# Performance work log

Hardware: AMD Instinct MI355X
Metric: run time of the kernel (lower is better)

## Reference

```python
"""Hybrid decoder trunk: parallel head groups (Hymba-style) of stick-breaking attention and differential attention.

Each layer is one pre-RMSNorm mixer sub-layer. A single combined input projection produces the
q/k/v/gate columns of both head groups. The stick-breaking group has no positional encoding. The
differential group uses partial rotary on the first quarter of each q/k head dim. Each group's
output is multiplied by its own SiLU gate path, the groups are concatenated and passed through one
output projection, then added to the residual. A per-layer input embedding p[i] is then projected to
D_MODEL, gated by a sigmoid of the normalised residual, and added. A final RMSNorm closes the trunk.

Inputs:  x (BATCH, SEQ, D_MODEL) f32, p (DEPTH, BATCH, SEQ, 256) f32, plus weights.
Output:  (BATCH, SEQ, D_MODEL).
"""
import math
import jax, jax.numpy as jnp
from jax import lax
import numpy as np

D_MODEL = 2048
BATCH = 8
SEQ = 2048
DEPTH = 1

D_MIX = D_MODEL
SB_HEADS = 8
SB_HEAD_DIM = 128
SB_WIDTH = SB_HEADS * SB_HEAD_DIM
DF_HEADS = 8
DF_QK_DIM = 64
DF_V_DIM = 2 * DF_QK_DIM
DF_WIDTH = DF_HEADS * DF_V_DIM
ROPE_DIM = DF_QK_DIM // 4
ROPE_THETA = 500000.0
PLE_DIM = 256
Q_BLOCK = 128
NORM_EPS = 1e-6
SUBLN_EPS = 1e-5
LAMBDA_STD = 0.1
IN_SIZES = (SB_WIDTH, SB_WIDTH, SB_WIDTH, SB_WIDTH,
            DF_HEADS * 2 * DF_QK_DIM, DF_HEADS * 2 * DF_QK_DIM,
            DF_WIDTH, DF_WIDTH)
IN_COLS = sum(IN_SIZES)


def rmsnorm(x, g, eps=NORM_EPS):
    xf = x.astype(jnp.float32)
    y = xf * lax.rsqrt(jnp.mean(xf * xf, axis=-1, keepdims=True) + eps)
    return (y * g.astype(jnp.float32)).astype(x.dtype)


def partial_rope(x, pos):
    half = ROPE_DIM // 2
    inv_freq = ROPE_THETA ** (-jnp.arange(0, ROPE_DIM, 2, dtype=jnp.float32) / ROPE_DIM)
    ang = pos.astype(jnp.float32)[:, None] * inv_freq[None, :]
    cos = jnp.cos(ang)[:, None, None, :].astype(x.dtype)
    sin = jnp.sin(ang)[:, None, None, :].astype(x.dtype)
    x1 = x[..., :half]
    x2 = x[..., half:ROPE_DIM]
    rot = jnp.concatenate([x1 * cos - x2 * sin, x2 * cos + x1 * sin], axis=-1)
    return jnp.concatenate([rot, x[..., ROPE_DIM:]], axis=-1)


def stick_breaking_attention(q, k, v):
    """q, k, v: (B, S, H, D). A[t,s] = beta_ts * prod_{s<j<t}(1-beta_tj), s<t only."""
    B, S, H, Dh = q.shape
    nb = S // Q_BLOCK
    scale = Dh ** -0.5
    kpos = jnp.arange(S)
    qb = q.reshape(B, nb, Q_BLOCK, H, Dh).transpose(1, 0, 2, 3, 4)

    def block(args):
        qi, bi = args
        z = jnp.einsum('bqhd,bkhd->bhqk', qi, k).astype(jnp.float32) * scale
        qpos = bi * Q_BLOCK + jnp.arange(Q_BLOCK)
        mask = kpos[None, :] < qpos[:, None]
        log_not_beta = jnp.where(mask, -jax.nn.softplus(z), 0.0)
        later = lax.cumsum(log_not_beta, axis=3, reverse=True) - log_not_beta
        w = jnp.where(mask, jnp.exp(jax.nn.log_sigmoid(z) + later), 0.0)
        return jnp.einsum('bhqk,bkhd->bqhd', w.astype(v.dtype), v)

    out = lax.map(block, (qb, jnp.arange(nb)))
    return out.transpose(1, 0, 2, 3, 4).reshape(B, S, H, Dh)


def differential_attention(q, k, v, lam):
    """q, k: (B, S, H, 2, dq); v: (B, S, H, dv). (softmax1 - lam*softmax2) @ v, causal."""
    B, S, H, _, dq = q.shape
    nb = S // Q_BLOCK
    scale = dq ** -0.5
    kpos = jnp.arange(S)
    qb = q.reshape(B, nb, Q_BLOCK, H, 2, dq).transpose(1, 0, 2, 3, 4, 5)

    def block(args):
        qi, bi = args
        s = jnp.einsum('bqhcd,bkhcd->bhcqk', qi, k).astype(jnp.float32) * scale
        qpos = bi * Q_BLOCK + jnp.arange(Q_BLOCK)
        mask = kpos[None, :] <= qpos[:, None]
        pr = jax.nn.softmax(jnp.where(mask, s, -jnp.inf), axis=-1)
        a = pr[:, :, 0] - lam * pr[:, :, 1]
        return jnp.einsum('bhqk,bkhd->bqhd', a.astype(v.dtype), v)

    out = lax.map(block, (qb, jnp.arange(nb)))
    return out.transpose(1, 0, 2, 3, 4).reshape(B, S, H, v.shape[-1])


def setup_inputs(seed: int = 0) -> dict:
    key = jax.random.key(seed)
    ks = jax.random.split(key, 16)
    f32 = jnp.float32
    nrm = lambda k, shape, scale: jax.random.normal(k, shape, f32) * scale
    return {
        "x": nrm(ks[0], (BATCH, SEQ, D_MODEL), 1.0),
        "p": nrm(ks[1], (DEPTH, BATCH, SEQ, PLE_DIM), 1.0),
        "norm_mix_g": 1.0 + nrm(ks[2], (DEPTH, D_MODEL), 0.02),
        "w_in": nrm(ks[3], (DEPTH, D_MODEL, IN_COLS), D_MODEL ** -0.5),
        "lambda_q1": nrm(ks[4], (DEPTH, DF_QK_DIM), LAMBDA_STD),
        "lambda_k1": nrm(ks[5], (DEPTH, DF_QK_DIM), LAMBDA_STD),
        "lambda_q2": nrm(ks[6], (DEPTH, DF_QK_DIM), LAMBDA_STD),
        "lambda_k2": nrm(ks[7], (DEPTH, DF_QK_DIM), LAMBDA_STD),
        "subln_g": 1.0 + nrm(ks[8], (DEPTH, DF_V_DIM), 0.02),
        "w_out": nrm(ks[9], (DEPTH, D_MIX, D_MODEL), D_MIX ** -0.5),
        "norm_ple_g": 1.0 + nrm(ks[10], (DEPTH, D_MODEL), 0.02),
        "w_ple_gate": nrm(ks[11], (DEPTH, D_MODEL, D_MODEL), D_MODEL ** -0.5),
        "w_ple_proj": nrm(ks[12], (DEPTH, PLE_DIM, D_MODEL), PLE_DIM ** -0.5),
        "norm_final_g": 1.0 + nrm(ks[13], (D_MODEL,), 0.02),
    }


def reference(x, p, norm_mix_g, w_in, lambda_q1, lambda_k1, lambda_q2, lambda_k2, subln_g,
              w_out, norm_ple_g, w_ple_gate, w_ple_proj, norm_final_g):
    B, S, _ = x.shape
    pos = jnp.arange(S)
    split_at = [int(v) for v in np.cumsum(IN_SIZES)[:-1]]
    h = x
    for i in range(DEPTH):
        lambda_init = 0.8 - 0.6 * math.exp(-0.3 * i)
        hn = rmsnorm(h, norm_mix_g[i])
        proj = hn @ w_in[i]
        sb_q, sb_k, sb_v, sb_g, df_q, df_k, df_v, df_g = jnp.split(proj, split_at, axis=-1)

        sb_shape = (B, S, SB_HEADS, SB_HEAD_DIM)
        sb_out = stick_breaking_attention(sb_q.reshape(sb_shape), sb_k.reshape(sb_shape),
                                          sb_v.reshape(sb_shape)).reshape(B, S, SB_WIDTH)

        qk_shape = (B, S, DF_HEADS, 2, DF_QK_DIM)
        dq = partial_rope(df_q.reshape(qk_shape), pos)
        dk = partial_rope(df_k.reshape(qk_shape), pos)
        lam = (jnp.exp(jnp.sum(lambda_q1[i] * lambda_k1[i]).astype(jnp.float32))
               - jnp.exp(jnp.sum(lambda_q2[i] * lambda_k2[i]).astype(jnp.float32))
               + lambda_init)
        df_out = differential_attention(dq, dk, df_v.reshape(B, S, DF_HEADS, DF_V_DIM), lam)
        df_out = rmsnorm(df_out, subln_g[i], SUBLN_EPS) * (1.0 - lambda_init)
        df_out = df_out.reshape(B, S, DF_WIDTH)

        mixed = jnp.concatenate([sb_out * jax.nn.silu(sb_g), df_out * jax.nn.silu(df_g)], axis=-1)
        h = h + mixed @ w_out[i]

        gate = jax.nn.sigmoid(rmsnorm(h, norm_ple_g[i]) @ w_ple_gate[i])
        h = h + gate * (p[i] @ w_ple_proj[i])
    return rmsnorm(h, norm_final_g)
```

## Files before the change

### kernel.hip

```cpp
#include <hip/hip_runtime.h>
#include <hip/hip_cooperative_groups.h>
#include <cstdio>
#include <cstdint>
namespace cg = cooperative_groups;
__device__ __forceinline__ int opaque_tid() { int t = (int)threadIdx.x; asm volatile("" : "+v"(t)); return t; }
#ifndef PROBE_DUP
#define PROBE_DUP 0
#endif
namespace pg8 {
#define PG8_LAS __attribute__((address_space(3)))
typedef unsigned short bf16_t;
typedef short bf16x8 __attribute__((ext_vector_type(8)));
typedef float f32x4 __attribute__((ext_vector_type(4)));
typedef unsigned u32x4 __attribute__((ext_vector_type(4)));
constexpr int BM = 256, BK = 64, HALF = 128, HTB = HALF * BK * 2  , STAGE_BYTES = 8 * HTB, NXCD = 8, WGM = 8;

__host__ __device__ __forceinline__ int lds_byte(int r, int c) { const int st = (r >> 4) * 2 + (c >> 5), rr = r & 15, cc = c & 31, ob = rr * 64 + cc * 2; return st * 1024 + (ob ^ (((ob >> 9) & 1) << 5)); }
__host__ __device__ __forceinline__ void stage_rc(int b, int& R, int& C) { const int st = b / 1024, sb = b % 1024, swz = sb ^ (((sb >> 9) & 1) << 5); R = (st >> 1) * 16 + swz / 64; C = (st & 1) * 32 + (swz % 64) / 2; }
__host__ __device__ __forceinline__ int perm32(int rho) { const int n = rho >> 4, i = rho & 15; return 8 * (i >> 2) + 4 * n + (i & 3); }

struct Unit { int pm, pn; };
struct Gemm { const bf16_t* A; const bf16_t* Bt; int M, N, K; };

struct StaticOrder {
// ... 129 lines not shown
#undef PG8_BAR
#undef PG8_SCHED
}
}
#define LAS __attribute__((address_space(3)))
typedef unsigned short bf16_t;
typedef short bf16x8 __attribute__((ext_vector_type(8)));
typedef float f32x4 __attribute__((ext_vector_type(4)));
typedef float f32x2 __attribute__((ext_vector_type(2)));
typedef float f32x16 __attribute__((ext_vector_type(16)));
typedef unsigned u32x4 __attribute__((ext_vector_type(4)));
typedef unsigned u32x2 __attribute__((ext_vector_type(2)));

constexpr int NTOK = 16384, DM = 2048, SEQ = 2048, NBATCH = 8, PLE = 256;
constexpr int NPROJ = 6144;
constexpr int PQ_SB = 0, PK_SB = 1024, PG_SB = 2048, PQ_DF = 3072, PK_DF = 4096, PG_DF = 5120;
constexpr float LOG2E = 1.4426950408889634f;
constexpr float SBQ_SCALE = 0.08838834764831845f * LOG2E;
constexpr float DFQ_SCALE = 0.125f * LOG2E;
constexpr float NORM_EPS = 1e-6f, SUBLN_EPS = 1e-5f;
constexpr float LAMBDA_INIT = 0.2f;

constexpr size_t MiB = 1u << 20;
constexpr size_t WS_CTL = 0;
constexpr size_t CTL_SS2 = 0, CTL_SS3 = 65536, CTL_LAM = 131072, CTL_ROPE = 262144, CTL_BAR = 524288, CTL_BAR_BYTES = 16384;
constexpr size_t WS_WIN = 2 * MiB, WS_WOUT = 34 * MiB, WS_WGATE = 42 * MiB, WS_WPROJ = 50 * MiB, WS_PB = 52 * MiB;
constexpr size_t WS_XN = 64 * MiB, WS_MIXED = 64 * MiB;
constexpr size_t WS_PROJ = 128 * MiB, WS_VT = 320 * MiB, WS_KIMG = 384 * MiB, WS_END = 448 * MiB;
constexpr size_t WS_HB = 128 * MiB, WS_PLE = 192 * MiB;
constexpr size_t WS_H2B = 64 * MiB;

constexpr int LDS_BYTES = 131072 + 1024;

__device__ __forceinline__ unsigned cvt_pk(float lo, float hi) { unsigned r; asm volatile("v_cvt_pk_bf16_f32 %0, %1, %2" : "=v"(r) : "v"(lo), "v"(hi)); return r; }
__device__ __forceinline__ float bf_lo(unsigned w) { return __uint_as_float(w << 16); }
__device__ __forceinline__ float bf_hi(unsigned w) { return __uint_as_float(w & 0xffff0000u); }
__device__ __forceinline__ float wave_sum(float v) {
#pragma unroll
    for (int o = 1; o < 64; o <<= 1) v += __shfl_xor(v, o);
    return v;
}
__device__ __forceinline__ float fast_exp2(float x) { return __builtin_amdgcn_exp2f(x); }
__device__ __forceinline__ float fast_log2(float x) { return __builtin_amdgcn_logf(x); }
__device__ __forceinline__ float silu_f(float x) { return x * __builtin_amdgcn_rcpf(1.f + fast_exp2(-x * LOG2E)); }
__device__ __forceinline__ float sigmoid_f(float x) { return __builtin_amdgcn_rcpf(1.f + fast_exp2(-x * LOG2E)); }

namespace pg8 {
struct EpiBf16 {
    static constexpr bool PERM = true, AFTER_DRAIN = false;
    bf16_t* O; int ldc;
    __device__ __forceinline__ void operator()(const f32x4 (&acc)[2][2][4][2], const Unit& u, int wr, int wc, int fr, int fq) const {
        const int row0 = u.pm * BM + wr * 64 + fr; const int col0 = u.pn * BM + wc * 32 + 8 * fq;
#pragma unroll
        for (int ai = 0; ai < 2; ++ai)
#pragma unroll
            for (int m = 0; m < 4; ++m) { bf16_t* rowp = O + (size_t)(row0 + ai * HALF + m * 16) * ldc + col0;
#pragma unroll
                for (int bj = 0; bj < 2; ++bj) { const f32x4 v0 = acc[ai][bj][m][0], v1 = acc[ai][bj][m][1];
                    u32x4 w; w.x = cvt_pk_bf16(v0[0], v0[1]); w.y = cvt_pk_bf16(v0[2], v0[3]); w.z = cvt_pk_bf16(v1[0], v1[1]); w.w = cvt_pk_bf16(v1[2], v1[3]);
                    *(u32x4*)(rowp + bj * HALF) = w; } }
    }
};
struct EpiProj {
    static constexpr bool PERM = true, AFTER_DRAIN = false;
    bf16_t* O; const float* rope; bf16_t* KI;
    __device__ __forceinline__ void operator()(const f32x4 (&acc)[2][2][4][2], const Unit& u, int wr, int wc, int fr, int fq) const {
        const int row0 = u.pm * BM + wr * 64 + fr; const int col0 = u.pn * BM + wc * 32 + 8 * fq;
// ... 15 lines not shown
                        f32x4 a, b;
                        a[0] = v0[0] * cs0[0] - v0[1] * cs0[1]; a[1] = v0[1] * cs0[0] + v0[0] * cs0[1];
                        a[2] = v0[2] * cs0[2] - v0[3] * cs0[3]; a[3] = v0[3] * cs0[2] + v0[2] * cs0[3];
                        b[0] = v1[0] * cs1[0] - v1[1] * cs1[1]; b[1] = v1[1] * cs1[0] + v1[0] * cs1[1];
                        b[2] = v1[2] * cs1[2] - v1[3] * cs1[3]; b[3] = v1[3] * cs1[2] + v1[2] * cs1[3];
                        v0 = a; v1 = b; }
                    if (dosilu) {
#pragma unroll
                        for (int j = 0; j < 4; ++j) { v0[j] = silu_f(v0[j]); v1[j] = silu_f(v1[j]); } }
                    v0 = v0 * sc; v1 = v1 * sc;
                    u32x4 w; w.x = cvt_pk_bf16(v0[0], v0[1]); w.y = cvt_pk_bf16(v0[2], v0[3]); w.z = cvt_pk_bf16(v1[0], v1[1]); w.w = cvt_pk_bf16(v1[2], v1[3]);
                    *(u32x4*)(rowp + ((kind == 1 || kind == 4) ? bj * SEQ * 128 : bj * HALF)) = w; } }
    }
};
struct EpiVt {
    static constexpr bool PERM = true, AFTER_DRAIN = false;
    bf16_t* O;
    __device__ __forceinline__ void operator()(const f32x4 (&acc)[2][2][4][2], const Unit& u, int wr, int wc, int fr, int fq) const {
        const int row0 = u.pm * BM + wr * 64 + fr; const int col0 = u.pn * BM + wc * 32 + 8 * fq;
        const int p0 = (fq & 1) ? 4 : 0, p1 = (fq & 1) ? 12 : 8;
#pragma unroll
        for (int ai = 0; ai < 2; ++ai)
#pragma unroll
            for (int m = 0; m < 4; ++m) { const int row = row0 + ai * HALF + m * 16; const int gh = row >> 7, d = row & 127;
#pragma unroll
                for (int bj = 0; bj < 2; ++bj) { const int col = col0 + bj * HALF; const int b = col >> 11, sq = col & (SEQ - 1);
                    bf16_t* tp = O + ((size_t)((((gh >> 3) * 8 + b) * 8 + (gh & 7)) * 32 + (sq >> 6)) * 128 + d) * 64 + (sq & 48);
                    const f32x4 v0 = acc[ai][bj][m][0], v1 = acc[ai][bj][m][1];
                    u32x2 w0, w1; w0.x = cvt_pk_bf16(v0[0], v0[1]); w0.y = cvt_pk_bf16(v0[2], v0[3]); w1.x = cvt_pk_bf16(v1[0], v1[1]); w1.y = cvt_pk_bf16(v1[2], v1[3]);
                    *(u32x2*)(tp + p0) = w0; *(u32x2*)(tp + p1) = w1; } }
    }
};
struct EpiRes {
    static constexpr bool PERM = false, AFTER_DRAIN = false;
    const float* x; bf16_t* hb; float* ss;
    __device__ __forceinline__ void operator()(const f32x4 (&acc)[2][2][4][2], const Unit& u, int wr, int wc, int fr, int fq) const {
        const int row0 = u.pm * BM + wr * 64 + fr; const int col0 = u.pn * BM + wc * 32 + 4 * fq;
#pragma unroll
        for (int ai = 0; ai < 2; ++ai)
#pragma unroll
            for (int m = 0; m < 4; ++m) { const int row = row0 + ai * HALF + m * 16; const size_t off = (size_t)row * DM + col0; float q = 0.f;
#pragma unroll
                for (int bj = 0; bj < 2; ++bj)
#pragma unroll
                    for (int n = 0; n < 2; ++n) { const size_t o2 = off + bj * HALF + n * 16; const f32x4 hv = *(const f32x4*)(x + o2) + acc[ai][bj][m][n];
                        u32x2 w; w.x = cvt_pk_bf16(hv[0], hv[1]); w.y = cvt_pk_bf16(hv[2], hv[3]); *(u32x2*)(hb + o2) = w;
                        q += (hv[0] * hv[0] + hv[1] * hv[1]) + (hv[2] * hv[2] + hv[3] * hv[3]); }
                q += __shfl_xor(q, 16); q += __shfl_xor(q, 32);
                if (fq == 0) atomicAdd(ss + row, q); }
    }
};
struct EpiGate {
    static constexpr bool PERM = false, AFTER_DRAIN = false;
    const bf16_t* hb; bf16_t* h2b; const bf16_t* ple; const float* ss2; float* ss3;
    __device__ __forceinline__ void operator()(const f32x4 (&acc)[2][2][4][2], const Unit& u, int wr, int wc, int fr, int fq) const {
        const int row0 = u.pm * BM + wr * 64 + fr; const int col0 = u.pn * BM + wc * 32 + 4 * fq;
#pragma unroll
        for (int ai = 0; ai < 2; ++ai)
#pragma unroll
            for (int m = 0; m < 4; ++m) { const int row = row0 + ai * HALF + m * 16; const size_t off = (size_t)row * DM + col0; float q = 0.f;
                const float rstd = rsqrtf(ss2[row] * (1.f / DM) + NORM_EPS);
#pragma unroll
                for (int bj = 0; bj < 2; ++bj)
#pragma unroll
                    for (int n = 0; n < 2; ++n) { const size_t o2 = off + bj * HALF + n * 16; const u32x2 hw = *(const u32x2*)(hb + o2); const f32x4 hv = {bf_lo(hw.x), bf_hi(hw.x), bf_lo(hw.y), bf_hi(hw.y)}; const u32x2 pw = *(const u32x2*)(ple + o2);
                        const f32x4 a = acc[ai][bj][m][n] * rstd; f32x4 h2;
                        h2[0] = hv[0] + sigmoid_f(a[0]) * bf_lo(pw.x); h2[1] = hv[1] + sigmoid_f(a[1]) * bf_hi(pw.x);
                        h2[2] = hv[2] + sigmoid_f(a[2]) * bf_lo(pw.y); h2[3] = hv[3] + sigmoid_f(a[3]) * bf_hi(pw.y);
                        u32x2 w2; w2.x = cvt_pk_bf16(h2[0], h2[1]); w2.y = cvt_pk_bf16(h2[2], h2[3]); *(u32x2*)(h2b + o2) = w2;
                        q += (h2[0] * h2[0] + h2[1] * h2[1]) + (h2[2] * h2[2] + h2[3] * h2[3]); }
                q += __shfl_xor(q, 16); q += __shfl_xor(q, 32);
                if (fq == 0) atomicAdd(ss3 + row, q); }
    }
};
}
namespace att {
constexpr int KP = 272, VP = 144, KT_BYTES = 64 * KP, VT_BYTES = 128 * VP, BUF_BYTES = KT_BYTES + VT_BYTES;
constexpr int FLAG_OFF = 2 * BUF_BYTES;
constexpr int XP = 132;
constexpr float R_DONE = 152.0f;

template <bool MASK>
__device__ __forceinline__ void sb_block(const f32x16& sv, int kbase, int tq, int h, float& R, bf16x8 (&pf)[2]) {
    float c[16];
#pragma unroll
    for (int i = 0; i < 16; ++i) {
        const float z = sv[i];
        const float spv = fmaxf(z, 0.f) + fast_log2(1.f + fast_exp2(-fabsf(z)));
        c[i] = (!MASK || (kbase + 8 * (i >> 2) + (i & 3) < tq)) ? spv : 0.f;
    }
    float T[4], OT[4], pr[4], suf[4];
#pragma unroll
    for (int g = 0; g < 4; ++g) { c[4 * g + 2] += c[4 * g + 3]; c[4 * g + 1] += c[4 * g + 2]; c[4 * g] += c[4 * g + 1]; T[g] = c[4 * g]; }
#pragma unroll
    for (int g = 0; g < 4; ++g) { OT[g] = __shfl_xor(T[g], 32); pr[g] = T[g] + OT[g]; }
    suf[3] = 0.f; suf[2] = pr[3]; suf[1] = suf[2] + pr[2]; suf[0] = suf[1] + pr[1];
    float w[16];
#pragma unroll
    for (int g = 0; g < 4; ++g) { const float off = R + suf[g] + (h == 0 ? OT[g] : 0.f);
#pragma unroll
        for (int j = 0; j < 4; ++j) { const int i = 4 * g + j; const float e = fast_exp2(sv[i] - (off + c[i])); w[i] = (!MASK || (kbase + 8 * (i >> 2) + (i & 3) < tq)) ? e : 0.f; } }
    R += suf[0] + pr[0];
#pragma unroll
// ... 125 lines not shown
            }
            if (MODE == 1) {
                __builtin_amdgcn_sched_barrier(0);
#pragma unroll
                for (int d = 2; d < 4; ++d)
#pragma unroll
                    for (int kb = 0; kb < 2; ++kb)
#pragma unroll
                        for (int sp = 0; sp < 2; ++sp) vf[d][kb][sp] = *(const LAS bf16x8*)(lds + bo + vfrag + d * 32 * VP + (32 * kb + 16 * sp) * 2);
                __builtin_amdgcn_sched_barrier(0);
            }
#pragma unroll
            for (int d = 0; d < 4; ++d)
#pragma unroll
                for (int kb = 0; kb < 2; ++kb)
#pragma unroll
                    for (int sp = 0; sp < 2; ++sp) {
                        const bf16x8 a = (MODE == 1) ? vf[d][kb][sp] : *(const LAS bf16x8*)(lds + bo + vfrag + d * 32 * VP + (32 * kb + 16 * sp) * 2);
                        o[d] = __builtin_amdgcn_mfma_f32_32x32x16_bf16(a, pf[kb][sp], o[d], 0, 0, 0);
                    }
        }
        if (t > 0) ATT_STORE((cur ^ 1) * BUF_BYTES);
        if (MODE == 0) { if (lane == 0) flags[(it & 1) * 8 + wid] = wdone ? 1 : 0; }
        __syncthreads();
        if (t == 0) break;
        if (MODE == 0) { int alld = 1;
#pragma unroll
            for (int w2 = 0; w2 < 8; ++w2) alld &= flags[(it & 1) * 8 + w2];
            if (alld) break; }
        cur ^= 1;
    }
#undef ATT_LOAD
#undef ATT_STORE
    const size_t tok = tokbase + tq;
    if (MODE == 0) {
        const bf16_t* gp = PROJ + tok * NPROJ + PG_SB + hh * 128 + 4 * h;
        bf16_t* op = MIXED + tok * DM + hh * 128 + 4 * h;
#pragma unroll
        for (int d = 0; d < 4; ++d)
#pragma unroll
            for (int g = 0; g < 4; ++g) { const u32x2 gw = *(const u32x2*)(gp + 32 * d + 8 * g);
                u32x2 ow; ow.x = cvt_pk(o[d][4 * g] * bf_lo(gw.x), o[d][4 * g + 1] * bf_hi(gw.x)); ow.y = cvt_pk(o[d][4 * g + 2] * bf_lo(gw.y), o[d][4 * g + 3] * bf_hi(gw.y));
                *(u32x2*)(op + 32 * d + 8 * g) = ow; }
    } else {
        const float lt = l_run + __shfl_xor(l_run, 32);
        const float inv = 1.f / lt;
        LAS float* xq = (LAS float*)lds + (qg * 32 + r) * XP + 4 * h;
        if (role == 1) {
            const float f = inv * lam;
#pragma unroll
            for (int d = 0; d < 4; ++d)
#pragma unroll
                for (int g = 0; g < 4; ++g) *(LAS f32x4*)(xq + 32 * d + 8 * g) = (f32x4){o[d][4 * g] * f, o[d][4 * g + 1] * f, o[d][4 * g + 2] * f, o[d][4 * g + 3] * f};
        }
        __syncthreads();
        if (role == 0) {
            float q = 0.f;
#pragma unroll
            for (int d = 0; d < 4; ++d)
#pragma unroll
                for (int g = 0; g < 4; ++g) { const f32x4 x2 = *(const LAS f32x4*)(xq + 32 * d + 8 * g);
#pragma unroll
                    for (int j = 0; j < 4; ++j) { const float v = o[d][4 * g + j] * inv - x2[j]; o[d][4 * g + j] = v; q += v * v; } }
            q += __shfl_xor(q, 32);
            const float rs = rsqrtf(q * (1.f / 128.f) + SUBLN_EPS) * (1.f - LAMBDA_INIT);
            const bf16_t* gp = PROJ + tok * NPROJ + PG_DF + hh * 128 + 4 * h;
            bf16_t* op = MIXED + tok * DM + 1024 + hh * 128 + 4 * h;
            const float* sg = subln_g + 4 * h;
#pragma unroll
            for (int d = 0; d < 4; ++d)
#pragma unroll
                for (int g = 0; g < 4; ++g) { const u32x2 gw = *(const u32x2*)(gp + 32 * d + 8 * g); const f32x4 sv = *(const f32x4*)(sg + 32 * d + 8 * g);
                    u32x2 ow; ow.x = cvt_pk(o[d][4 * g] * rs * sv[0] * bf_lo(gw.x), o[d][4 * g + 1] * rs * sv[1] * bf_hi(gw.x));
                    ow.y = cvt_pk(o[d][4 * g + 2] * rs * sv[2] * bf_lo(gw.y), o[d][4 * g + 3] * rs * sv[3] * bf_hi(gw.y));
                    *(u32x2*)(op + 32 * d + 8 * g) = ow; }
        }
    }
}
}
#define XB_TMO      128
#define XB_XCNT(j)  (256  + 64 * (j))
#define XB_XSUB(j)  (1280 + 64 * (j))
#define XB_XGEN(j)  (2304 + 64 * (j))
#define XB_TOP      3328
#define XB_TOPGEN   3392
#define XCD_BAR_WORDS 3456
#define XB_SPIN_CAP (1u << 18)

__device__ __forceinline__ unsigned xb_ld(unsigned* p)              { return __hip_atomic_load(p, __ATOMIC_RELAXED, __HIP_MEMORY_SCOPE_AGENT); }
__device__ __forceinline__ unsigned xb_add(unsigned* p, unsigned v) { return __hip_atomic_fetch_add(p, v, __ATOMIC_RELAXED, __HIP_MEMORY_SCOPE_AGENT); }
__device__ __forceinline__ unsigned xb_xcc_id() { return (unsigned)__builtin_amdgcn_s_getreg((3 << 11) | 20) & 0xFu; }
#define XB_SPIN(cond, bar) do { unsigned _sp = 0; while (cond) { __builtin_amdgcn_s_sleep(1); \
    if ((++_sp & 255u) == 0u) { if (xb_ld(&(bar)[XB_TMO])) break; if (_sp > XB_SPIN_CAP) { atomicAdd(&(bar)[XB_TMO], 1u); break; } } } } while (0)

struct XcdBarrier {
    unsigned* bar; unsigned x;
    volatile LAS unsigned* st;
};

__device__ __forceinline__ XcdBarrier xcd_barrier_post(unsigned* bar, volatile LAS unsigned* st) {
    XcdBarrier b; b.bar = bar; b.x = xb_xcc_id(); b.st = st;
    if (threadIdx.x == 0) (void)xb_add(&bar[XB_XCNT(b.x)], 1u);
    return b;
}
__device__ __forceinline__ void xcd_barrier_complete(unsigned* bar, unsigned x, unsigned& nloc, unsigned& nx) {
    const unsigned G = gridDim.x * gridDim.y * gridDim.z;
    unsigned sum, cnt, mine, sp = 0u;
    for (;;) {
// ... 132 lines not shown
            f32x4 gv[8], va[8], vb[8];
            { const f32x4* gr = (const f32x4*)a.in[2] + lane;
#pragma unroll
              for (int j = 0; j < 8; ++j) gv[j] = gr[64 * j]; }
            int m = gw;
            if (m < NTOK) rms_load(x + (size_t)m * DM, va, lane);
            for (; m < NTOK; m += 2 * NGW) {
                const int m1 = m + NGW, m2 = m + 2 * NGW;
                if (m1 < NTOK) rms_load(x + (size_t)m1 * DM, vb, lane);
                rms_finish(va, gv, XN + (size_t)m * DM, lane);
                if (m2 < NTOK) rms_load(x + (size_t)m2 * DM, va, lane);
                if (m1 < NTOK) rms_finish(vb, gv, XN + (size_t)m1 * DM, lane);
            }
        }
        for (int i = gt; i < NTOK * PLE / 8; i += NGT) { const f32x4 v0 = ((const f32x4*)a.in[1])[2 * i], v1 = ((const f32x4*)a.in[1])[2 * i + 1];
            u32x4 w; w.x = cvt_pk(v0[0], v0[1]); w.y = cvt_pk(v0[2], v0[3]); w.z = cvt_pk(v1[0], v1[1]); w.w = cvt_pk(v1[2], v1[3]); ((u32x4*)PB)[i] = w; }
    }
    xcd_barrier(xb);
    for (int rep_ = 0; rep_ < ((PROBE_DUP & 2) ? 2 : 1); ++rep_) {
        if (rep_) __syncthreads();
        { pg8::Gemm g{XN, WIN, NTOK, NPROJ, DM}; pg8::StaticOrder S; S.init(NTOK, NPROJ, G, bx); pg8::EpiProj E{PROJ, rope, KIMG};
          pg8::gemm_phase<pg8::EpiProj, pg8::StaticOrder, true, true>(lds, g, S, E); }
        __syncthreads();
        { pg8::Gemm g{WIN + (size_t)NPROJ * DM, XN, 2048, NTOK, DM}; pg8::StaticOrder S; S.init(2048, NTOK, G, bx); pg8::EpiVt E{VT};
          pg8::gemm_phase<pg8::EpiVt, pg8::StaticOrder, true, true>(lds, g, S, E); }
    }
    xcd_barrier(xb);
    for (int rep_ = 0; rep_ < ((PROBE_DUP & 4) ? 2 : 1); ++rep_) {
        const float lam = lamp[0];
        for (int su = vcu; su < 256; su += G) {
            const int grp = su >> 4, j = su & 15;
#pragma unroll 1
            for (int k = 0; k < 4; ++k) { const int bh = 4 * grp + k; const int qb = (k & 1) ? 15 - j : j;
                att::attn_unit<1>(lds, PROJ, KIMG, VT, MIXED, bh >> 3, bh & 7, qb, lam, a.in[8]); }
        }
#pragma unroll 1
        for (int u = vcu; u < 512; u += G) att::attn_unit<0>(lds, PROJ, KIMG, VT, MIXED, (u >> 3) >> 3, (u >> 3) & 7, u & 7, lam, a.in[8]);
    }
    xcd_barrier(xb);
    {
        __syncthreads();
        { pg8::Gemm g{MIXED, WOUT, NTOK, DM, DM}; pg8::StaticOrder S; S.init(NTOK, DM, G, bx); pg8::EpiRes E{x, HB, ss2};
          pg8::gemm_phase<pg8::EpiRes, pg8::StaticOrder, true, true>(lds, g, S, E); }
        __syncthreads();
        { pg8::Gemm g{PB, WPROJ, NTOK, DM, PLE}; pg8::StaticOrder S; S.init(NTOK, DM, G, bx); pg8::EpiBf16 E{PLEB, DM};
          pg8::gemm_phase<pg8::EpiBf16, pg8::StaticOrder, true, true>(lds, g, S, E); }
    }
    xcd_barrier(xb);
    {
        pg8::Gemm g{HB, WGATE, NTOK, DM, DM}; pg8::StaticOrder S; S.init(NTOK, DM, G, bx); pg8::EpiGate E{HB, H2B, PLEB, ss2, ss3};
        pg8::gemm_phase<pg8::EpiGate, pg8::StaticOrder, true, true>(lds, g, S, E);
    }
    xcd_barrier(xb);
    {
        const int tid5 = opaque_tid(), lane = tid5 & 63, wave = __builtin_amdgcn_readfirstlane(tid5 >> 6);
        const int gw = bx * 8 + wave, NGW = G * 8; const f32x4* gr = (const f32x4*)a.in[13];
        for (int m = gw; m < NTOK; m += NGW) { const float rstd = rsqrtf(ss3[m] * (1.f / DM) + NORM_EPS); f32x4* orow = (f32x4*)(out + (size_t)m * DM); const u32x4* hrow = (const u32x4*)(H2B + (size_t)m * DM);
#pragma unroll
            for (int j = 0; j < 4; ++j) { const int c = lane + 64 * j; const u32x4 hw = hrow[c]; const f32x4 g0 = gr[2 * c], g1 = gr[2 * c + 1];
                orow[2 * c] = (f32x4){bf_lo(hw.x) * rstd * g0[0], bf_hi(hw.x) * rstd * g0[1], bf_lo(hw.y) * rstd * g0[2], bf_hi(hw.y) * rstd * g0[3]};
                orow[2 * c + 1] = (f32x4){bf_lo(hw.z) * rstd * g1[0], bf_hi(hw.z) * rstd * g1[1], bf_lo(hw.w) * rstd * g1[2], bf_hi(hw.w) * rstd * g1[3]}; } }
    }
}

extern "C" void kernel_launch(void* const* d_in, const int* in_sizes, int n_in, void* d_out, int out_size, void* d_ws, size_t ws_size, hipStream_t stream) {
    static int grid = 0;
    if (grid == 0) {
// ... 18 lines not shown
```

Measured before the change: 1.165 ms.

## Stage attention outputs through LDS for coalesced gated stores and add dedicated diff-attention kernel

Attention epilogues now write unscaled outputs to an LDS staging buffer, then reread them as 16-byte rows and apply the SiLU gate with coalesced gate loads and MIXED stores. A new specialised differential-attention unit interleaves PV MFMAs with the softmax max/exp work using sched barriers and permlane swaps. The residual and gate GEMM epilogues switch to the permuted layout so they use 16-byte loads and stores. The bf16 pack helper moves from inline asm to a builtin conversion. Rounding the attention output to bf16 before the gate multiply adds an extra rounding step, and the LDS staging adds register and LDS pressure.

```diff
diff --git a/kernel.hip b/kernel.hip
--- a/kernel.hip
+++ b/kernel.hip
@@ -185,7 +185,8 @@
 
 constexpr int LDS_BYTES = 131072 + 1024;
 
-__device__ __forceinline__ unsigned cvt_pk(float lo, float hi) { unsigned r; asm volatile("v_cvt_pk_bf16_f32 %0, %1, %2" : "=v"(r) : "v"(lo), "v"(hi)); return r; }
+typedef __bf16 bf16x2_t __attribute__((ext_vector_type(2)));
+__device__ __forceinline__ unsigned cvt_pk(float lo, float hi) { f32x2 v = {lo, hi}; bf16x2_t b = __builtin_convertvector(v, bf16x2_t); return __builtin_bit_cast(unsigned, b); }
 __device__ __forceinline__ float bf_lo(unsigned w) { return __uint_as_float(w << 16); }
 __device__ __forceinline__ float bf_hi(unsigned w) { return __uint_as_float(w & 0xffff0000u); }
 __device__ __forceinline__ float wave_sum(float v) {
@@ -267,43 +268,44 @@
     }
 };
 struct EpiRes {
-    static constexpr bool PERM = false, AFTER_DRAIN = false;
+    static constexpr bool PERM = true, AFTER_DRAIN = false;
     const float* x; bf16_t* hb; float* ss;
     __device__ __forceinline__ void operator()(const f32x4 (&acc)[2][2][4][2], const Unit& u, int wr, int wc, int fr, int fq) const {
-        const int row0 = u.pm * BM + wr * 64 + fr; const int col0 = u.pn * BM + wc * 32 + 4 * fq;
+        const int row0 = u.pm * BM + wr * 64 + fr; const int col0 = u.pn * BM + wc * 32 + 8 * fq;
 #pragma unroll
         for (int ai = 0; ai < 2; ++ai)
 #pragma unroll
             for (int m = 0; m < 4; ++m) { const int row = row0 + ai * HALF + m * 16; const size_t off = (size_t)row * DM + col0; float q = 0.f;
 #pragma unroll
-                for (int bj = 0; bj < 2; ++bj)
-#pragma unroll
-                    for (int n = 0; n < 2; ++n) { const size_t o2 = off + bj * HALF + n * 16; const f32x4 hv = *(const f32x4*)(x + o2) + acc[ai][bj][m][n];
-                        u32x2 w; w.x = cvt_pk_bf16(hv[0], hv[1]); w.y = cvt_pk_bf16(hv[2], hv[3]); *(u32x2*)(hb + o2) = w;
-                        q += (hv[0] * hv[0] + hv[1] * hv[1]) + (hv[2] * hv[2] + hv[3] * hv[3]); }
+                for (int bj = 0; bj < 2; ++bj) { const size_t o2 = off + bj * HALF;
+                    const f32x4 h0 = *(const f32x4*)(x + o2) + acc[ai][bj][m][0], h1 = *(const f32x4*)(x + o2 + 4) + acc[ai][bj][m][1];
+                    u32x4 w; w.x = cvt_pk_bf16(h0[0], h0[1]); w.y = cvt_pk_bf16(h0[2], h0[3]); w.z = cvt_pk_bf16(h1[0], h1[1]); w.w = cvt_pk_bf16(h1[2], h1[3]);
+                    *(u32x4*)(hb + o2) = w;
+                    q += ((h0[0] * h0[0] + h0[1] * h0[1]) + (h0[2] * h0[2] + h0[3] * h0[3])) + ((h1[0] * h1[0] + h1[1] * h1[1]) + (h1[2] * h1[2] + h1[3] * h1[3])); }
                 q += __shfl_xor(q, 16); q += __shfl_xor(q, 32);
                 if (fq == 0) atomicAdd(ss + row, q); }
     }
 };
 struct EpiGate {
-    static constexpr bool PERM = false, AFTER_DRAIN = false;
+    static constexpr bool PERM = true, AFTER_DRAIN = false;
     const bf16_t* hb; bf16_t* h2b; const bf16_t* ple; const float* ss2; float* ss3;
     __device__ __forceinline__ void operator()(const f32x4 (&acc)[2][2][4][2], const Unit& u, int wr, int wc, int fr, int fq) const {
-        const int row0 = u.pm * BM + wr * 64 + fr; const int col0 = u.pn * BM + wc * 32 + 4 * fq;
+        const int row0 = u.pm * BM + wr * 64 + fr; const int col0 = u.pn * BM + wc * 32 + 8 * fq;
 #pragma unroll
         for (int ai = 0; ai < 2; ++ai)
 #pragma unroll
             for (int m = 0; m < 4; ++m) { const int row = row0 + ai * HALF + m * 16; const size_t off = (size_t)row * DM + col0; float q = 0.f;
                 const float rstd = rsqrtf(ss2[row] * (1.f / DM) + NORM_EPS);
 #pragma unroll
-                for (int bj = 0; bj < 2; ++bj)
-#pragma unroll
-                    for (int n = 0; n < 2; ++n) { const size_t o2 = off + bj * HALF + n * 16; const u32x2 hw = *(const u32x2*)(hb + o2); const f32x4 hv = {bf_lo(hw.x), bf_hi(hw.x), bf_lo(hw.y), bf_hi(hw.y)}; const u32x2 pw = *(const u32x2*)(ple + o2);
-                        const f32x4 a = acc[ai][bj][m][n] * rstd; f32x4 h2;
-                        h2[0] = hv[0] + sigmoid_f(a[0]) * bf_lo(pw.x); h2[1] = hv[1] + sigmoid_f(a[1]) * bf_hi(pw.x);
-                        h2[2] = hv[2] + sigmoid_f(a[2]) * bf_lo(pw.y); h2[3] = hv[3] + sigmoid_f(a[3]) * bf_hi(pw.y);
-                        u32x2 w2; w2.x = cvt_pk_bf16(h2[0], h2[1]); w2.y = cvt_pk_bf16(h2[2], h2[3]); *(u32x2*)(h2b + o2) = w2;
-                        q += (h2[0] * h2[0] + h2[1] * h2[1]) + (h2[2] * h2[2] + h2[3] * h2[3]); }
+                for (int bj = 0; bj < 2; ++bj) { const size_t o2 = off + bj * HALF; const u32x4 hw = *(const u32x4*)(hb + o2); const u32x4 pw = *(const u32x4*)(ple + o2);
+                    const f32x4 a0 = acc[ai][bj][m][0] * rstd, a1 = acc[ai][bj][m][1] * rstd; f32x4 g0, g1;
+                    g0[0] = bf_lo(hw.x) + sigmoid_f(a0[0]) * bf_lo(pw.x); g0[1] = bf_hi(hw.x) + sigmoid_f(a0[1]) * bf_hi(pw.x);
+                    g0[2] = bf_lo(hw.y) + sigmoid_f(a0[2]) * bf_lo(pw.y); g0[3] = bf_hi(hw.y) + sigmoid_f(a0[3]) * bf_hi(pw.y);
+                    g1[0] = bf_lo(hw.z) + sigmoid_f(a1[0]) * bf_lo(pw.z); g1[1] = bf_hi(hw.z) + sigmoid_f(a1[1]) * bf_hi(pw.z);
+                    g1[2] = bf_lo(hw.w) + sigmoid_f(a1[2]) * bf_lo(pw.w); g1[3] = bf_hi(hw.w) + sigmoid_f(a1[3]) * bf_hi(pw.w);
+                    u32x4 w2; w2.x = cvt_pk_bf16(g0[0], g0[1]); w2.y = cvt_pk_bf16(g0[2], g0[3]); w2.z = cvt_pk_bf16(g1[0], g1[1]); w2.w = cvt_pk_bf16(g1[2], g1[3]);
+                    *(u32x4*)(h2b + o2) = w2;
+                    q += ((g0[0] * g0[0] + g0[1] * g0[1]) + (g0[2] * g0[2] + g0[3] * g0[3])) + ((g1[0] * g1[0] + g1[1] * g1[1]) + (g1[2] * g1[2] + g1[3] * g1[3])); }
                 q += __shfl_xor(q, 16); q += __shfl_xor(q, 32);
                 if (fq == 0) atomicAdd(ss3 + row, q); }
     }
@@ -495,16 +497,23 @@
     }
 #undef ATT_LOAD
 #undef ATT_STORE
-    const size_t tok = tokbase + tq;
+    const int erow = lane >> 4, ech = lane & 15;
+    const size_t tok0 = tokbase + q0w;
+    if (MODE == 0 || role == 0) {
+    }
+    u32x4 gw[8];
+    if (MODE == 0 || role == 0) {
+        const bf16_t* gp = PROJ + (tok0 + erow) * NPROJ + (MODE == 0 ? PG_SB : PG_DF) + hh * 128 + ech * 8;
+#pragma unroll
+        for (int i = 0; i < 8; ++i) gw[i] = *(const u32x4*)(gp + (size_t)(4 * i) * NPROJ);
+    }
+    LAS unsigned char* stg = lds + (MODE == 0 ? wid * 8704 : 69632 + qg * 8704);
     if (MODE == 0) {
-        const bf16_t* gp = PROJ + tok * NPROJ + PG_SB + hh * 128 + 4 * h;
-        bf16_t* op = MIXED + tok * DM + hh * 128 + 4 * h;
 #pragma unroll
         for (int d = 0; d < 4; ++d)
 #pragma unroll
-            for (int g = 0; g < 4; ++g) { const u32x2 gw = *(const u32x2*)(gp + 32 * d + 8 * g);
-                u32x2 ow; ow.x = cvt_pk(o[d][4 * g] * bf_lo(gw.x), o[d][4 * g + 1] * bf_hi(gw.x)); ow.y = cvt_pk(o[d][4 * g + 2] * bf_lo(gw.y), o[d][4 * g + 3] * bf_hi(gw.y));
-                *(u32x2*)(op + 32 * d + 8 * g) = ow; }
+            for (int g = 0; g < 4; ++g) { u32x2 w; w.x = cvt_pk(o[d][4 * g], o[d][4 * g + 1]); w.y = cvt_pk(o[d][4 * g + 2], o[d][4 * g + 3]);
+                *(LAS u32x2*)(stg + r * 272 + (32 * d + 8 * g + 4 * h) * 2) = w; }
     } else {
         const float lt = l_run + __shfl_xor(l_run, 32);
         const float inv = 1.f / lt;
@@ -527,16 +536,290 @@
                     for (int j = 0; j < 4; ++j) { const float v = o[d][4 * g + j] * inv - x2[j]; o[d][4 * g + j] = v; q += v * v; } }
             q += __shfl_xor(q, 32);
             const float rs = rsqrtf(q * (1.f / 128.f) + SUBLN_EPS) * (1.f - LAMBDA_INIT);
-            const bf16_t* gp = PROJ + tok * NPROJ + PG_DF + hh * 128 + 4 * h;
-            bf16_t* op = MIXED + tok * DM + 1024 + hh * 128 + 4 * h;
             const float* sg = subln_g + 4 * h;
 #pragma unroll
             for (int d = 0; d < 4; ++d)
 #pragma unroll
-                for (int g = 0; g < 4; ++g) { const u32x2 gw = *(const u32x2*)(gp + 32 * d + 8 * g); const f32x4 sv = *(const f32x4*)(sg + 32 * d + 8 * g);
-                    u32x2 ow; ow.x = cvt_pk(o[d][4 * g] * rs * sv[0] * bf_lo(gw.x), o[d][4 * g + 1] * rs * sv[1] * bf_hi(gw.x));
-                    ow.y = cvt_pk(o[d][4 * g + 2] * rs * sv[2] * bf_lo(gw.y), o[d][4 * g + 3] * rs * sv[3] * bf_hi(gw.y));
-                    *(u32x2*)(op + 32 * d + 8 * g) = ow; }
+                for (int g = 0; g < 4; ++g) { const f32x4 sv = *(const f32x4*)(sg + 32 * d + 8 * g);
+                    u32x2 w; w.x = cvt_pk(o[d][4 * g] * rs * sv[0], o[d][4 * g + 1] * rs * sv[1]); w.y = cvt_pk(o[d][4 * g + 2] * rs * sv[2], o[d][4 * g + 3] * rs * sv[3]);
+                    *(LAS u32x2*)(stg + r * 272 + (32 * d + 8 * g + 4 * h) * 2) = w; }
+        }
+    }
+    if (MODE == 0 || role == 0) {
+        asm volatile("s_waitcnt lgkmcnt(0)" ::: "memory");
+        bf16_t* op = MIXED + (tok0 + erow) * DM + (MODE == 0 ? 0 : 1024) + hh * 128 + ech * 8;
+#pragma unroll
+        for (int i = 0; i < 8; ++i) { const u32x4 ov = *(const LAS u32x4*)(stg + (4 * i + erow) * 272 + ech * 16); const u32x4 g4 = gw[i];
+            u32x4 w; w.x = cvt_pk(bf_lo(ov.x) * bf_lo(g4.x), bf_hi(ov.x) * bf_hi(g4.x)); w.y = cvt_pk(bf_lo(ov.y) * bf_lo(g4.y), bf_hi(ov.y) * bf_hi(g4.y));
+            w.z = cvt_pk(bf_lo(ov.z) * bf_lo(g4.z), bf_hi(ov.z) * bf_hi(g4.z)); w.w = cvt_pk(bf_lo(ov.w) * bf_lo(g4.w), bf_hi(ov.w) * bf_hi(g4.w));
+            *(u32x4*)(op + (size_t)(4 * i) * DM) = w; }
+    }
+}
+
+__device__ __forceinline__ void attn_unit_df(LAS unsigned char* lds, const bf16_t* __restrict__ PROJ, const bf16_t* __restrict__ KIMG, const bf16_t* __restrict__ VT, bf16_t* __restrict__ MIXED,
+                                             int b, int hh, int qblk, float lam, const float* __restrict__ subln_g) {
+    constexpr int VB0 = 2 * KT_BYTES;
+    const int tid = opaque_tid(), lane = tid & 63, r = lane & 31, h = lane >> 5;
+    const int wid = __builtin_amdgcn_readfirstlane(tid >> 6);
+    const int qg = wid & 3, role = wid >> 2;
+    const int Q0 = qblk * 128, q0w = Q0 + 32 * qg, tq = q0w + r;
+    const size_t tokbase = (size_t)b * SEQ;
+    const int gbh = (8 + b) * 8 + hh;
+    const bf16_t* Kg = KIMG + (size_t)gbh * SEQ * 128;
+    const bf16_t* Vg = VT + (size_t)gbh * 32 * 8192;
+    bf16x8 qf[4];
+    { const bf16_t* qp = PROJ + (tokbase + tq) * NPROJ + PQ_DF + hh * 128 + role * 64 + 8 * h;
+#pragma unroll
+      for (int ks = 0; ks < 4; ++ks) qf[ks] = *(const bf16x8*)(qp + 16 * ks); }
+    f32x16 o[4];
+#pragma unroll
+    for (int d = 0; d < 4; ++d)
+#pragma unroll
+        for (int i = 0; i < 16; ++i) o[d][i] = 0.f;
+    float m_run = -1e30f, l_run = 0.f, alpha = 1.f;
+    const int kr0 = tid >> 4, kc = tid & 15, vr0 = tid >> 3, vc = tid & 7;
+    const int kst = kr0 * KP + kc * 16, vst = vr0 * VP + vc * 16;
+    const bf16_t* kgl = Kg + tid * 8;
+    const bf16_t* vgl = Vg + tid * 8;
+    u32x4 kreg[2], vreg[2];
+#define DF_LOAD(t) do { _Pragma("unroll") for (int i_ = 0; i_ < 2; ++i_) { \
+        kreg[i_] = *(const u32x4*)(kgl + (size_t)(t) * 8192 + i_ * 4096); \
+        vreg[i_] = *(const u32x4*)(vgl + (size_t)(t) * 8192 + i_ * 4096); } } while (0)
+#define DF_STORE(ko, vo) do { _Pragma("unroll") for (int i_ = 0; i_ < 2; ++i_) { \
+        *(LAS u32x4*)(lds + (ko) + kst + i_ * 32 * KP) = kreg[i_]; \
+        *(LAS u32x4*)(lds + (vo) + vst + i_ * 64 * VP) = vreg[i_]; } } while (0)
+#define DF_VLOAD(vo) do { _Pragma("unroll") for (int d_ = 0; d_ < 4; ++d_) _Pragma("unroll") for (int kb_ = 0; kb_ < 2; ++kb_) _Pragma("unroll") for (int sp_ = 0; sp_ < 2; ++sp_) \
+        vf[d_][kb_][sp_] = *(const LAS bf16x8*)(lds + (vo) + vfrag + d_ * 32 * VP + (32 * kb_ + 16 * sp_) * 2); } while (0)
+#define DF_PV() do { _Pragma("unroll") for (int d_ = 0; d_ < 4; ++d_) _Pragma("unroll") for (int kb_ = 0; kb_ < 2; ++kb_) _Pragma("unroll") for (int sp_ = 0; sp_ < 2; ++sp_) \
+        o[d_] = __builtin_amdgcn_mfma_f32_32x32x16_bf16(vf[d_][kb_][sp_], pf[kb_][sp_], o[d_], 0, 0, 0); } while (0)
+#define DF_RESCALE() do { if (!__all(alpha == 1.f)) { _Pragma("unroll") for (int d_ = 0; d_ < 4; ++d_) _Pragma("unroll") for (int i_ = 0; i_ < 16; ++i_) o[d_][i_] *= alpha; } } while (0)
+    const int tl = (Q0 + 127) >> 6, NT = tl + 1;
+    const int kfrag = r * KP + (role * 64 + 8 * h) * 2;
+    const int vfrag = r * VP + (8 * h) * 2;
+    __syncthreads();
+    DF_LOAD(tl); DF_STORE(0, VB0);
+    __syncthreads();
+    bool have_p = false;
+    bf16x8 pf[2][2];
+    for (int i = 0; i < NT; ++i) {
+        const int t = tl - i, k0 = 64 * t;
+        if (t > 0) DF_LOAD(t - 1);
+        if (k0 <= q0w + 31) {
+            const int ko = (i & 1) * KT_BYTES;
+            bf16x8 kf[2][4];
+#pragma unroll
+            for (int kb = 0; kb < 2; ++kb)
+#pragma unroll
+                for (int ks = 0; ks < 4; ++ks) kf[kb][ks] = *(const LAS bf16x8*)(lds + ko + kfrag + kb * 32 * KP + ks * 32);
+            f32x16 s[2];
+#pragma unroll
+            for (int kb = 0; kb < 2; ++kb) {
+#pragma unroll
+                for (int j = 0; j < 16; ++j) s[kb][j] = 0.f;
+#pragma unroll
+                for (int ks = 0; ks < 4; ++ks) s[kb] = __builtin_amdgcn_mfma_f32_32x32x16_bf16(kf[kb][ks], qf[ks], s[kb], 0, 0, 0);
+            }
+            if (!have_p) {
+                float mx = -1e30f;
+#pragma unroll
+                for (int kb = 0; kb < 2; ++kb) { const int kbase = k0 + 32 * kb + 4 * h;
+#pragma unroll
+                    for (int j = 0; j < 16; ++j) { const int key = kbase + 8 * (j >> 2) + (j & 3); const float v = (key <= tq) ? s[kb][j] : -1e30f; s[kb][j] = v; mx = fmaxf(mx, v); } }
+                mx = fmaxf(mx, __shfl_xor(mx, 32));
+                m_run = mx; alpha = 1.f;
+                float ls = 0.f;
+#pragma unroll
+                for (int kb = 0; kb < 2; ++kb) {
+#pragma unroll
+                    for (int j = 0; j < 16; ++j) { const float p = fast_exp2(s[kb][j] - mx); s[kb][j] = p; ls += p; }
+#pragma unroll
+                    for (int sp = 0; sp < 2; ++sp) { u32x4 p; p.x = cvt_pk(s[kb][8 * sp], s[kb][8 * sp + 1]); p.y = cvt_pk(s[kb][8 * sp + 2], s[kb][8 * sp + 3]); p.z = cvt_pk(s[kb][8 * sp + 4], s[kb][8 * sp + 5]); p.w = cvt_pk(s[kb][8 * sp + 6], s[kb][8 * sp + 7]);
+                        pf[kb][sp] = __builtin_bit_cast(bf16x8, p); }
+                }
+                l_run = ls;
+                have_p = true;
+            } else {
+                DF_RESCALE();
+                const int vo = VB0 + ((i + 2) % 3) * VT_BYTES;
+                bf16x8 vf[2][2][2];
+                bf16x8 pn[2][2]; u32x4 pw[2][2];
+                float mx = -1e30f, ls = 0.f, m_new = 0.f;
+#define DF_VL(g) do { _Pragma("unroll") for (int kb_ = 0; kb_ < 2; ++kb_) _Pragma("unroll") for (int sp_ = 0; sp_ < 2; ++sp_) \
+        vf[(g) & 1][kb_][sp_] = *(const LAS bf16x8*)(lds + vo + vfrag + (g) * 32 * VP + (32 * kb_ + 16 * sp_) * 2); } while (0)
+#define DF_MF(k) o[(k) >> 2] = __builtin_amdgcn_mfma_f32_32x32x16_bf16(vf[((k) >> 2) & 1][((k) >> 1) & 1][(k) & 1], pf[((k) >> 1) & 1][(k) & 1], o[(k) >> 2], 0, 0, 0)
+#define DF_S(e) s[(e) >> 4][(e) & 15]
+                DF_VL(0); DF_VL(1);
+                __builtin_amdgcn_sched_barrier(0);
+                DF_MF(0);
+                mx = fmaxf(fmaxf(mx, DF_S(0)), DF_S(1));
+                mx = fmaxf(fmaxf(mx, DF_S(2)), DF_S(3));
+                mx = fmaxf(fmaxf(mx, DF_S(4)), DF_S(5));
+                mx = fmaxf(fmaxf(mx, DF_S(6)), DF_S(7));
+                __builtin_amdgcn_sched_barrier(0);
+                DF_MF(1);
+                mx = fmaxf(fmaxf(mx, DF_S(8)), DF_S(9));
+                mx = fmaxf(fmaxf(mx, DF_S(10)), DF_S(11));
+                mx = fmaxf(fmaxf(mx, DF_S(12)), DF_S(13));
+                mx = fmaxf(fmaxf(mx, DF_S(14)), DF_S(15));
+                __builtin_amdgcn_sched_barrier(0);
+                DF_MF(2);
+                mx = fmaxf(fmaxf(mx, DF_S(16)), DF_S(17));
+                mx = fmaxf(fmaxf(mx, DF_S(18)), DF_S(19));
+                mx = fmaxf(fmaxf(mx, DF_S(20)), DF_S(21));
+                mx = fmaxf(fmaxf(mx, DF_S(22)), DF_S(23));
+                __builtin_amdgcn_sched_barrier(0);
+                DF_MF(3);
+                mx = fmaxf(fmaxf(mx, DF_S(24)), DF_S(25));
+                mx = fmaxf(fmaxf(mx, DF_S(26)), DF_S(27));
+                mx = fmaxf(fmaxf(mx, DF_S(28)), DF_S(29));
+                mx = fmaxf(fmaxf(mx, DF_S(30)), DF_S(31));
+                { auto rr = __builtin_amdgcn_permlane32_swap(__float_as_uint(mx), __float_as_uint(mx), false, false); mx = fmaxf(__uint_as_float(rr[0]), __uint_as_float(rr[1])); }
+                m_new = fmaxf(m_run, mx); alpha = fast_exp2(m_run - m_new); m_run = m_new;
+                __builtin_amdgcn_sched_barrier(0);
+                DF_VL(2);
+                DF_MF(4);
+                { const float p = fast_exp2(DF_S(0) - m_new); DF_S(0) = p; ls += p; }
+                { const float p = fast_exp2(DF_S(1) - m_new); DF_S(1) = p; ls += p; }
+                pw[0][0][0] = cvt_pk(DF_S(0), DF_S(1));
+                { const float p = fast_exp2(DF_S(2) - m_new); DF_S(2) = p; ls += p; }
+                __builtin_amdgcn_sched_barrier(0);
+                DF_MF(5);
+                { const float p = fast_exp2(DF_S(3) - m_new); DF_S(3) = p; ls += p; }
+                pw[0][0][1] = cvt_pk(DF_S(2), DF_S(3));
+                { const float p = fast_exp2(DF_S(4) - m_new); DF_S(4) = p; ls += p; }
+                { const float p = fast_exp2(DF_S(5) - m_new); DF_S(5) = p; ls += p; }
+                pw[0][0][2] = cvt_pk(DF_S(4), DF_S(5));
+                __builtin_amdgcn_sched_barrier(0);
+                DF_MF(6);
+                { const float p = fast_exp2(DF_S(6) - m_new); DF_S(6) = p; ls += p; }
+                { const float p = fast_exp2(DF_S(7) - m_new); DF_S(7) = p; ls += p; }
+                pw[0][0][3] = cvt_pk(DF_S(6), DF_S(7));
+                { const float p = fast_exp2(DF_S(8) - m_new); DF_S(8) = p; ls += p; }
+                __builtin_amdgcn_sched_barrier(0);
+                DF_MF(7);
+                { const float p = fast_exp2(DF_S(9) - m_new); DF_S(9) = p; ls += p; }
+                pw[0][1][0] = cvt_pk(DF_S(8), DF_S(9));
+                { const float p = fast_exp2(DF_S(10) - m_new); DF_S(10) = p; ls += p; }
+                { const float p = fast_exp2(DF_S(11) - m_new); DF_S(11) = p; ls += p; }
+                pw[0][1][1] = cvt_pk(DF_S(10), DF_S(11));
+                __builtin_amdgcn_sched_barrier(0);
+                DF_VL(3);
+                DF_MF(8);
+                { const float p = fast_exp2(DF_S(12) - m_new); DF_S(12) = p; ls += p; }
+                { const float p = fast_exp2(DF_S(13) - m_new); DF_S(13) = p; ls += p; }
+                pw[0][1][2] = cvt_pk(DF_S(12), DF_S(13));
+                { const float p = fast_exp2(DF_S(14) - m_new); DF_S(14) = p; ls += p; }
+                __builtin_amdgcn_sched_barrier(0);
+                DF_MF(9);
+                { const float p = fast_exp2(DF_S(15) - m_new); DF_S(15) = p; ls += p; }
+                pw[0][1][3] = cvt_pk(DF_S(14), DF_S(15));
+                { const float p = fast_exp2(DF_S(16) - m_new); DF_S(16) = p; ls += p; }
+                { const float p = fast_exp2(DF_S(17) - m_new); DF_S(17) = p; ls += p; }
+                pw[1][0][0] = cvt_pk(DF_S(16), DF_S(17));
+                __builtin_amdgcn_sched_barrier(0);
+                DF_MF(10);
+                { const float p = fast_exp2(DF_S(18) - m_new); DF_S(18) = p; ls += p; }
+                { const float p = fast_exp2(DF_S(19) - m_new); DF_S(19) = p; ls += p; }
+                pw[1][0][1] = cvt_pk(DF_S(18), DF_S(19));
+                { const float p = fast_exp2(DF_S(20) - m_new); DF_S(20) = p; ls += p; }
+                __builtin_amdgcn_sched_barrier(0);
+                DF_MF(11);
+                { const float p = fast_exp2(DF_S(21) - m_new); DF_S(21) = p; ls += p; }
+                pw[1][0][2] = cvt_pk(DF_S(20), DF_S(21));
+                { const float p = fast_exp2(DF_S(22) - m_new); DF_S(22) = p; ls += p; }
+                { const float p = fast_exp2(DF_S(23) - m_new); DF_S(23) = p; ls += p; }
+                pw[1][0][3] = cvt_pk(DF_S(22), DF_S(23));
+                __builtin_amdgcn_sched_barrier(0);
+                DF_MF(12);
+                { const float p = fast_exp2(DF_S(24) - m_new); DF_S(24) = p; ls += p; }
+                { const float p = fast_exp2(DF_S(25) - m_new); DF_S(25) = p; ls += p; }
+                pw[1][1][0] = cvt_pk(DF_S(24), DF_S(25));
+                __builtin_amdgcn_sched_barrier(0);
+                DF_MF(13);
+                { const float p = fast_exp2(DF_S(26) - m_new); DF_S(26) = p; ls += p; }
+                { const float p = fast_exp2(DF_S(27) - m_new); DF_S(27) = p; ls += p; }
+                pw[1][1][1] = cvt_pk(DF_S(26), DF_S(27));
+                __builtin_amdgcn_sched_barrier(0);
+                DF_MF(14);
+                { const float p = fast_exp2(DF_S(28) - m_new); DF_S(28) = p; ls += p; }
+                { const float p = fast_exp2(DF_S(29) - m_new); DF_S(29) = p; ls += p; }
+                pw[1][1][2] = cvt_pk(DF_S(28), DF_S(29));
+                __builtin_amdgcn_sched_barrier(0);
+                DF_MF(15);
+                { const float p = fast_exp2(DF_S(30) - m_new); DF_S(30) = p; ls += p; }
+                { const float p = fast_exp2(DF_S(31) - m_new); DF_S(31) = p; ls += p; }
+                pw[1][1][3] = cvt_pk(DF_S(30), DF_S(31));
+                __builtin_amdgcn_sched_barrier(0);
+                l_run = l_run * alpha + ls;
+#pragma unroll
+                for (int kb = 0; kb < 2; ++kb)
+#pragma unroll
+                    for (int sp = 0; sp < 2; ++sp) pf[kb][sp] = __builtin_bit_cast(bf16x8, pw[kb][sp]);
+#undef DF_VL
+#undef DF_MF
+#undef DF_S
+            }
+        }
+        if (t > 0) DF_STORE(((i + 1) & 1) * KT_BYTES, VB0 + ((i + 1) % 3) * VT_BYTES);
+        __syncthreads();
+    }
+    if (have_p) {
+        DF_RESCALE();
+        bf16x8 vf[4][2][2];
+        DF_VLOAD(VB0 + ((NT - 1) % 3) * VT_BYTES);
+        DF_PV();
+    }
+    __syncthreads();
+#undef DF_LOAD
+#undef DF_STORE
+#undef DF_VLOAD
+#undef DF_PV
+#undef DF_RESCALE
+    const int erow = lane >> 4, ech = lane & 15;
+    const size_t tok0 = tokbase + q0w;
+    u32x4 gw[8];
+    if (role == 0) {
+        const bf16_t* gp = PROJ + (tok0 + erow) * NPROJ + PG_DF + hh * 128 + ech * 8;
+#pragma unroll
+        for (int i = 0; i < 8; ++i) gw[i] = *(const u32x4*)(gp + (size_t)(4 * i) * NPROJ);
+    }
+    LAS unsigned char* stg = lds + 69632 + qg * 8704;
+    {
+        const float lt = l_run + __shfl_xor(l_run, 32);
+        const float inv = 1.f / lt;
+        LAS float* xq = (LAS float*)lds + (qg * 32 + r) * XP + 4 * h;
+        if (role == 1) {
+            const float f = inv * lam;
+#pragma unroll
+            for (int d = 0; d < 4; ++d)
+#pragma unroll
+                for (int g = 0; g < 4; ++g) *(LAS f32x4*)(xq + 32 * d + 8 * g) = (f32x4){o[d][4 * g] * f, o[d][4 * g + 1] * f, o[d][4 * g + 2] * f, o[d][4 * g + 3] * f};
+        }
+        __syncthreads();
+        if (role == 0) {
+            float q = 0.f;
+#pragma unroll
+            for (int d = 0; d < 4; ++d)
+#pragma unroll
+                for (int g = 0; g < 4; ++g) { const f32x4 x2 = *(const LAS f32x4*)(xq + 32 * d + 8 * g);
+#pragma unroll
+                    for (int j = 0; j < 4; ++j) { const float v = o[d][4 * g + j] * inv - x2[j]; o[d][4 * g + j] = v; q += v * v; } }
+            q += __shfl_xor(q, 32);
+            const float rs = rsqrtf(q * (1.f / 128.f) + SUBLN_EPS) * (1.f - LAMBDA_INIT);
+            const float* sg = subln_g + 4 * h;
+#pragma unroll
+            for (int d = 0; d < 4; ++d)
+#pragma unroll
+                for (int g = 0; g < 4; ++g) { const f32x4 sv = *(const f32x4*)(sg + 32 * d + 8 * g);
+                    u32x2 w; w.x = cvt_pk(o[d][4 * g] * rs * sv[0], o[d][4 * g + 1] * rs * sv[1]); w.y = cvt_pk(o[d][4 * g + 2] * rs * sv[2], o[d][4 * g + 3] * rs * sv[3]);
+                    *(LAS u32x2*)(stg + r * 272 + (32 * d + 8 * g + 4 * h) * 2) = w; }
+            asm volatile("s_waitcnt lgkmcnt(0)" ::: "memory");
+            bf16_t* op = MIXED + (tok0 + erow) * DM + 1024 + hh * 128 + ech * 8;
+#pragma unroll
+            for (int i = 0; i < 8; ++i) { const u32x4 ov = *(const LAS u32x4*)(stg + (4 * i + erow) * 272 + ech * 16); const u32x4 g4 = gw[i];
+                u32x4 w; w.x = cvt_pk(bf_lo(ov.x) * bf_lo(g4.x), bf_hi(ov.x) * bf_hi(g4.x)); w.y = cvt_pk(bf_lo(ov.y) * bf_lo(g4.y), bf_hi(ov.y) * bf_hi(g4.y));
+                w.z = cvt_pk(bf_lo(ov.z) * bf_lo(g4.z), bf_hi(ov.z) * bf_hi(g4.z)); w.w = cvt_pk(bf_lo(ov.w) * bf_lo(g4.w), bf_hi(ov.w) * bf_hi(g4.w));
+                *(u32x4*)(op + (size_t)(4 * i) * DM) = w; }
         }
     }
 }
@@ -735,7 +1018,7 @@
             const int grp = su >> 4, j = su & 15;
 #pragma unroll 1
             for (int k = 0; k < 4; ++k) { const int bh = 4 * grp + k; const int qb = (k & 1) ? 15 - j : j;
-                att::attn_unit<1>(lds, PROJ, KIMG, VT, MIXED, bh >> 3, bh & 7, qb, lam, a.in[8]); }
+                att::attn_unit_df(lds, PROJ, KIMG, VT, MIXED, bh >> 3, bh & 7, qb, lam, a.in[8]); }
         }
 #pragma unroll 1
         for (int u = vcu; u < 512; u += G) att::attn_unit<0>(lds, PROJ, KIMG, VT, MIXED, (u >> 3) >> 3, (u >> 3) & 7, u & 7, lam, a.in[8]);
```

New measurement: 1.135 ms. 1.03x faster.
